# Kernel optimization log

Hardware: AMD Instinct MI355X
Metric: run time of the kernel (lower is better)

The kernel has to match this reference:

```python
import jax, jax.numpy as jnp
from jax import lax

D_MODEL = 2048
BATCH = 1
SEQ = 8192
DEPTH = 2

GRID_W = 64
CTX_LEN = 256
HEAD_DIM = 128
N_BRANCH = 4
BRANCH_W = D_MODEL // N_BRANCH
A_HEADS = BRANCH_W // HEAD_DIM
A_KV_HEADS = A_HEADS // 2
KV_W = A_KV_HEADS * HEAD_DIM
ROPE_THETA = 10000.0
ROPE_HALF = HEAD_DIM // 4
Q_BLOCK = 128
B_GROUPS = 4
B_GROUP_W = BRANCH_W // B_GROUPS
POOL_WINDOWS = (2, 4, 8, 16)
C_GROUPS = 4
C_GROUP_W = BRANCH_W // C_GROUPS
C_CHUNK = 128
D_HEADS = BRANCH_W // HEAD_DIM
NA_WIN_H = 8
NA_WIN_W = 16
FFN_HIDDEN = -(-(8 * D_MODEL) // (3 * 256)) * 256
EPS = 1e-6

A_Q0 = 0
A_K0 = A_Q0 + A_HEADS * HEAD_DIM
A_V0 = A_K0 + KV_W
A_END = A_V0 + KV_W
B0 = A_END
B_END = B0 + BRANCH_W
C_U0 = B_END
C_V0 = C_U0 + BRANCH_W
C_END = C_V0 + BRANCH_W
D_Q0 = C_END
D_K0 = D_Q0 + D_HEADS * HEAD_DIM
D_V0 = D_K0 + D_HEADS * HEAD_DIM
D_END = D_V0 + D_HEADS * HEAD_DIM
G0 = D_END
IN_COLS = G0 + N_BRANCH * D_MODEL


def _rms(x, g):
    xf = x.astype(jnp.float32)
    y = xf * lax.rsqrt(jnp.mean(xf * xf, axis=-1, keepdims=True) + EPS)
    return (y * g.astype(jnp.float32)).astype(x.dtype)


def _layernorm(x, g, b):
    xf = x.astype(jnp.float32)
    mu = jnp.mean(xf, axis=-1, keepdims=True)
    var = jnp.mean(jnp.square(xf - mu), axis=-1, keepdims=True)
    y = (xf - mu) * lax.rsqrt(var + EPS) * g.astype(jnp.float32) + b.astype(jnp.float32)
    return y.astype(x.dtype)


def _modulate(h, shift, scale):
    return h * (1.0 + scale) + shift


def _heads(a):
    return a.reshape(a.shape[:-1] + (-1, HEAD_DIM))


def _rope_tables(n):
    t = jnp.arange(n)
    row = (t // GRID_W).astype(jnp.float32)
    col = (t % GRID_W).astype(jnp.float32)
    inv = ROPE_THETA ** (-jnp.arange(ROPE_HALF, dtype=jnp.float32) / ROPE_HALF)
    ang = jnp.concatenate([row[:, None] * inv, col[:, None] * inv], axis=-1)
    return jnp.cos(ang), jnp.sin(ang)


def _apply_rope(x, cos, sin):
    b, n, h, d = x.shape
    xr = x.reshape(b, n, h, 2, 2, ROPE_HALF)
    x1, x2 = xr[..., 0, :], xr[..., 1, :]
    cs = cos.reshape(n, 2, ROPE_HALF)[None, :, None].astype(x.dtype)
    sn = sin.reshape(n, 2, ROPE_HALF)[None, :, None].astype(x.dtype)
    return jnp.stack([x1 * cs - x2 * sn, x2 * cs + x1 * sn], axis=-2).reshape(b, n, h, d)


def _block_attention(q, k, v):
    b, n, h, d = q.shape
    hkv = k.shape[2]
    g = h // hkv
    qb = q.reshape(b, n // Q_BLOCK, Q_BLOCK, hkv, g, d).transpose(1, 0, 2, 3, 4, 5)
    scale = d ** -0.5

    def one(qblk):
        s = jnp.einsum('bqkgd,bskd->bkgqs', qblk, k).astype(jnp.float32) * scale
        p = jax.nn.softmax(s, axis=-1).astype(v.dtype)
        return jnp.einsum('bkgqs,bskd->bqkgd', p, v)

    o = lax.map(one, qb)
    return o.transpose(1, 0, 2, 3, 4, 5).reshape(b, n, h * d)


def _pool_mix(p, w, scale):
    b, n, _ = p.shape
    pg = p.reshape(b, n, B_GROUPS, B_GROUP_W).astype(jnp.float32)
    cs = jnp.concatenate([jnp.zeros_like(pg[:, :1]), jnp.cumsum(pg, axis=1)], axis=1)
    t = jnp.arange(n)[:, None]
    half = jnp.array(POOL_WINDOWS, jnp.int32)[None, :] // 2
    lo = jnp.clip(t - half, 0, n)
    hi = jnp.clip(t + half, 0, n)
    gidx = jnp.arange(B_GROUPS)[None, :]
    win = cs[:, hi, gidx] - cs[:, lo, gidx]
    mean = win / (hi - lo).astype(jnp.float32)[None, :, :, None]
    dlt = (mean - pg).astype(p.dtype)
    y = jnp.einsum('bngc,gce->bnge', dlt, w).reshape(b, n, BRANCH_W)
    return y * scale


def _chunk_mlp(u, v, g, bn, ws, bs):
    b, n, _ = v.shape
    vn = _layernorm(v, g, bn).reshape(b, n // C_CHUNK, C_CHUNK, C_GROUPS, C_GROUP_W)
    mixed = jnp.einsum('gpq,bkqgc->bkpgc', ws, vn) + bs.T[None, None, :, :, None]
    return u * mixed.reshape(b, n, BRANCH_W)


def _neighbourhood_attention(q, k, v, k_ctx, v_ctx, rpb, rows):
    b, n, h, d = q.shape
    wh = min(NA_WIN_H, rows)
    qg = q.reshape(b, rows, GRID_W, h, d)
    kg = k.reshape(b, rows, GRID_W, h, d)
    vg = v.reshape(b, rows, GRID_W, h, d)
    r = jnp.arange(rows)
    r0 = jnp.clip(r - wh // 2, 0, rows - wh)
    dr_idx = r0[:, None] + jnp.arange(wh)[None, :] - r[:, None] + (NA_WIN_H - 1)
    cc = jnp.arange(GRID_W)
    c0 = jnp.clip(cc - NA_WIN_W // 2, 0, GRID_W - NA_WIN_W)
    col_idx = c0[:, None] + jnp.arange(NA_WIN_W)[None, :]
    dc_idx = col_idx - cc[:, None] + (NA_WIN_W - 1)
    rpb_cols = rpb[:, :, dc_idx]
    scale = d ** -0.5
    n_loc = wh * NA_WIN_W

    def one_row(args):
        q_row, start, dr = args
        k_rows = lax.dynamic_slice_in_dim(kg, start, wh, axis=1)
        v_rows = lax.dynamic_slice_in_dim(vg, start, wh, axis=1)
        k_win = k_rows[:, :, col_idx]
        v_win = v_rows[:, :, col_idx]
        bias = rpb_cols[:, dr].transpose(0, 2, 1, 3).astype(jnp.float32)
        s_loc = jnp.einsum('bchd,bicjhd->bhcij', q_row, k_win).astype(jnp.float32) * scale + bias
        s_ctx = jnp.einsum('bchd,blhd->bhcl', q_row, k_ctx).astype(jnp.float32) * scale
        s = jnp.concatenate([s_loc.reshape(b, h, GRID_W, n_loc), s_ctx], axis=-1)
        p = jax.nn.softmax(s, axis=-1).astype(v.dtype)
        p_loc = p[..., :n_loc].reshape(b, h, GRID_W, wh, NA_WIN_W)
        p_ctx = p[..., n_loc:]
        return (jnp.einsum('bhcij,bicjhd->bchd', p_loc, v_win)
                + jnp.einsum('bhcl,blhd->bchd', p_ctx, v_ctx))

    o = lax.map(one_row, (qg.transpose(1, 0, 2, 3, 4), r0, dr_idx))
    return o.transpose(1, 0, 2, 3, 4).reshape(b, n, h * d)


def _merge(outs, gate_logits, w_br, w_o):
    y = jnp.einsum('bnik,ikd->bnid', outs, w_br)
    gates = jax.nn.sigmoid(gate_logits.reshape(y.shape))
    return jnp.sum(gates * y, axis=2) @ w_o


def _swiglu(h, wg, wu, wd):
    return (jax.nn.silu(h @ wg) * (h @ wu)) @ wd


def setup_inputs(seed: int = 0) -> dict:
    key = jax.random.key(seed)
    ks = jax.random.split(key, 25)
    L, D = DEPTH, D_MODEL

    def nrm(k, shape, s):
        return jax.random.normal(k, shape, jnp.float32) * s

    def gain(k, shape):
        return 1.0 + 0.02 * jax.random.normal(k, shape, jnp.float32)

    return {
        'x': nrm(ks[0], (BATCH, SEQ, D), 1.0),
        'c': nrm(ks[1], (BATCH, D), 1.0),
        'ctx': nrm(ks[2], (BATCH, CTX_LEN, D), 1.0),
        'c_ctx': nrm(ks[3], (D,), 1.0),
        'ada_w': nrm(ks[4], (L, D, 6 * D), 0.5 * D ** -0.5),
        'ada_b': nrm(ks[5], (L, 6 * D), 0.01),
        'norm_pre_mix': gain(ks[6], (L, D)),
        'norm_post_mix': gain(ks[7], (L, D)),
        'norm_pre_ffn': gain(ks[8], (L, D)),
        'norm_post_ffn': gain(ks[9], (L, D)),
        'w_in': nrm(ks[10], (L, D, IN_COLS), D ** -0.5),
        'a_q_norm': gain(ks[11], (L, HEAD_DIM)),
        'a_k_norm': gain(ks[12], (L, HEAD_DIM)),
        'b_w': nrm(ks[13], (L, B_GROUPS, B_GROUP_W, B_GROUP_W), B_GROUP_W ** -0.5),
        'b_scale': gain(ks[14], (L, BRANCH_W)),
        'c_norm_g': gain(ks[15], (L, BRANCH_W)),
        'c_norm_b': nrm(ks[16], (L, BRANCH_W), 0.02),
        'c_ws': nrm(ks[17], (L, C_GROUPS, C_CHUNK, C_CHUNK), C_CHUNK ** -0.5),
        'c_bs': gain(ks[18], (L, C_GROUPS, C_CHUNK)),
        'd_rpb': nrm(ks[19], (L, D_HEADS, 2 * NA_WIN_H - 1, 2 * NA_WIN_W - 1), 0.1),
        'w_br': nrm(ks[20], (L, N_BRANCH, BRANCH_W, D), BRANCH_W ** -0.5),
        'w_o': nrm(ks[21], (L, D, D), D ** -0.5),
        'w_gate': nrm(ks[22], (L, D, FFN_HIDDEN), D ** -0.5),
        'w_up': nrm(ks[23], (L, D, FFN_HIDDEN), D ** -0.5),
        'w_down': nrm(ks[24], (L, FFN_HIDDEN, D), FFN_HIDDEN ** -0.5),
    }


def reference(x, c, ctx, c_ctx, ada_w, ada_b, norm_pre_mix, norm_post_mix, norm_pre_ffn,
              norm_post_ffn, w_in, a_q_norm, a_k_norm, b_w, b_scale, c_norm_g, c_norm_b,
              c_ws, c_bs, d_rpb, w_br, w_o, w_gate, w_up, w_down):
    n = x.shape[1]
    rows = n // GRID_W
    cos, sin = _rope_tables(n)
    xl, xc = x, ctx
    for layer in range(DEPTH):
        last = layer == DEPTH - 1
        w = w_in[layer]
        mod_l = (jax.nn.silu(c) @ ada_w[layer] + ada_b[layer])[:, None, :]
        mod_c = (jax.nn.silu(c_ctx) @ ada_w[layer] + ada_b[layer])[None, None, :]
        sh_l, sc_l, g_l, shf_l, scf_l, gf_l = jnp.split(mod_l, 6, axis=-1)
        sh_c, sc_c, g_c, shf_c, scf_c, gf_c = jnp.split(mod_c, 6, axis=-1)

        hl = _modulate(_rms(xl, norm_pre_mix[layer]), sh_l, sc_l)
        hc = _modulate(_rms(xc, norm_pre_mix[layer]), sh_c, sc_c)

        if last:
            pc_a = hc @ w[:, A_K0:A_END]
            pc_d = hc @ w[:, D_K0:D_END]
        else:
            pc = hc @ w
            pc_a = pc[..., A_K0:A_END]
            pc_d = pc[..., D_K0:D_END]
        ka_c = _rms(_heads(pc_a[..., :KV_W]), a_k_norm[layer])
        va_c = _heads(pc_a[..., KV_W:])
        kd_c = _heads(pc_d[..., :BRANCH_W])
        vd_c = _heads(pc_d[..., BRANCH_W:])

        pl = hl @ w
        qa = _apply_rope(_rms(_heads(pl[..., A_Q0:A_K0]), a_q_norm[layer]), cos, sin)
        ka = _apply_rope(_rms(_heads(pl[..., A_K0:A_V0]), a_k_norm[layer]), cos, sin)
        va = _heads(pl[..., A_V0:A_END])
# ... rest of the reference not shown
```

## Files before the change

kernel.hip:

```cpp
#include <hip/hip_runtime.h>
#include <hip/hip_cooperative_groups.h>
#include <cstdio>
#include <cstdint>
namespace cg = cooperative_groups;

#ifndef MK_COOP
#define MK_COOP 1
#endif

typedef unsigned short bf16_t;
typedef short bf16x8 __attribute__((ext_vector_type(8)));
typedef float f32x4 __attribute__((ext_vector_type(4)));
typedef unsigned u32x4 __attribute__((ext_vector_type(4)));
typedef unsigned u32x2 __attribute__((ext_vector_type(2)));

constexpr int DM = 2048, SEQ = 8192, CTXL = 256, MR = SEQ + CTXL, NIN = 12288, FF = 5632, HD = 128, GW = 64;
constexpr int A_Q0 = 0, A_K0 = 512, A_V0 = 768, B0 = 1024, C_U0 = 1536, C_V0 = 2048, D_Q0 = 2560, D_K0 = 3072, D_V0 = 3584, G0 = 4096;
constexpr float EPS = 1e-6f;
constexpr int NTHR = 512, NWAVE = 8;
constexpr int LDS_BYTES = 147456;

enum { I_X = 0, I_C, I_CTX, I_CCTX, I_ADAW, I_ADAB, I_NPRE_MIX, I_NPOST_MIX, I_NPRE_FFN, I_NPOST_FFN, I_WIN, I_AQN, I_AKN, I_BW, I_BSCALE,
       I_CNG, I_CNB, I_CWS, I_CBS, I_RPB, I_WBR, I_WO, I_WG, I_WU, I_WD, N_IN };

// ... 6 lines not shown
constexpr size_t WS_X = 264 * MiB;
constexpr size_t WS_XN = 330 * MiB;
constexpr size_t WS_PL = 363 * MiB;
constexpr size_t WS_H = WS_PL;
constexpr size_t WS_OUTS = 561 * MiB;
constexpr size_t WS_DLT = 594 * MiB;
constexpr size_t WS_MRG = 603 * MiB;
constexpr size_t WS_MRGB = 669 * MiB;
constexpr size_t WS_END = 702 * MiB;

struct Args { const float* in[N_IN]; float* out; unsigned char* ws; int ph_lo, ph_hi; };

__device__ __forceinline__ unsigned f2bf(float f) { unsigned u = __builtin_bit_cast(unsigned, f); return (u + 0x7fffu + ((u >> 16) & 1u)) >> 16; }
__device__ __forceinline__ unsigned pk2(float lo, float hi) { return f2bf(lo) | (f2bf(hi) << 16); }
__device__ __forceinline__ float bflo(unsigned w) { return __builtin_bit_cast(float, w << 16); }
__device__ __forceinline__ float bfhi(unsigned w) { return __builtin_bit_cast(float, w & 0xffff0000u); }
__device__ __forceinline__ float bf2f(bf16_t h) { return __builtin_bit_cast(float, (unsigned)h << 16); }
__device__ __forceinline__ float wave_sum(float v) {
#pragma unroll
    for (int o = 32; o >= 1; o >>= 1) v += __shfl_xor(v, o);
    return v;
}
__device__ __forceinline__ int otid() { int t = threadIdx.x; asm volatile("" : "+v"(t)); return t; }
__device__ __forceinline__ float sigmoidf_(float x) { return __builtin_amdgcn_rcpf(1.f + __expf(-x)); }
__device__ __forceinline__ float siluf_(float x) { return x * __builtin_amdgcn_rcpf(1.f + __expf(-x)); }

struct Unit { int pm, pn; };
struct Gemm { const bf16_t* A; const bf16_t* Bt; int lda, ldb, K; };
constexpr int NXCD = 8, WGM = 8;
struct StaticOrder {
    int nM, nN, nwg, G, c;
    __device__ void init(int M, int N, int G_, int c_) { nM = M / 256; nN = N / 256; nwg = nM * nN; G = G_; c = c_; }
    __device__ bool next(int i, Unit& u) const {
        const long L = (long)i * G + c; if (L >= nwg) return false;
        int wgid = (int)L; { const int q = nwg / NXCD, r = nwg % NXCD, xcd = wgid % NXCD, off = wgid / NXCD; wgid = (xcd < r ? xcd * (q + 1) : r * (q + 1) + (xcd - r) * q) + off; }
        const int nig = WGM * nN, gid = wgid / nig, fm = gid * WGM, gsz = (nM - fm) < WGM ? (nM - fm) : WGM;
        u.pm = fm + ((wgid % nig) % gsz); u.pn = (wgid % nig) / gsz; return true;
    }
    __device__ __forceinline__ void a_ready(const Unit&) const {}
    __device__ __forceinline__ void done(const Unit&) const {}
};
struct ListOrder {
    int j, n, nM, pn0;
    __device__ bool next(int i, Unit& u) const { if (i > 0 || j < 0 || j >= n) return false; u.pm = j % nM; u.pn = pn0 + j / nM; return true; }
    __device__ __forceinline__ void a_ready(const Unit&) const {}
    __device__ __forceinline__ void done(const Unit&) const {}
// ... 40 lines not shown
    bf16_t* O; int ldc; const float* scale;
    __device__ __forceinline__ void operator()(const f32x4 (&acc)[2][2][4][2], const Unit& u, int wr, int wc, int fr, int fq) const {
#pragma unroll
        for (int bj = 0; bj < 2; ++bj) {
            const int col = u.pn * 256 + bj * 128 + wc * 32 + 8 * fq;
            const f32x4 s0 = *(const f32x4*)(scale + col), s1 = *(const f32x4*)(scale + col + 4);
#pragma unroll
            for (int ai = 0; ai < 2; ++ai)
#pragma unroll
                for (int m = 0; m < 4; ++m) {
                    const int row = u.pm * 256 + ai * 128 + wr * 64 + m * 16 + fr;
                    const f32x4 v0 = acc[ai][bj][m][0] * s0, v1 = acc[ai][bj][m][1] * s1;
                    u32x4 w; w.x = pk2(v0[0], v0[1]); w.y = pk2(v0[2], v0[3]); w.z = pk2(v1[0], v1[1]); w.w = pk2(v1[2], v1[3]);
                    *(u32x4*)(O + (size_t)row * ldc + col) = w;
                }
        }
    }
};
struct EpiMerge {
    static constexpr bool PERM = true, AFTER_DRAIN = false, KHOOK = true;
    const bf16_t* PL; bf16_t* MRGB;
    __device__ __forceinline__ void khook(f32x4 (&acc)[2][2][4][2], const Unit& u, int s, int wr, int wc, int fr, int fq) const {
#pragma unroll
        for (int ai = 0; ai < 2; ++ai)
#pragma unroll
            for (int mh = 0; mh < 2; ++mh) {
                size_t off = ((size_t)(u.pm * 256 + ai * 128 + wr * 64 + mh * 32 + fr) * NIN + G0 + (s - 1) * DM + u.pn * 256 + wc * 32 + 8 * fq) * 2;
                asm volatile("" : "+v"(off));
                const char* gp = (const char*)PL + off;
                u32x4 ga[2][2], gb[2][2];
#pragma unroll
                for (int mm = 0; mm < 2; ++mm)
#pragma unroll
                    for (int bj = 0; bj < 2; ++bj) { const char* p = gp + (size_t)mm * 16 * NIN * 2 + bj * 256; ga[mm][bj] = *(const u32x4*)p; gb[mm][bj] = *(const u32x4*)(p + DM * 2); }
                __builtin_amdgcn_sched_barrier(0);
#pragma unroll
                for (int mm = 0; mm < 2; ++mm)
#pragma unroll
                    for (int bj = 0; bj < 2; ++bj) {
                        const u32x4 a_ = ga[mm][bj], b_ = gb[mm][bj];
                        f32x4& v0 = acc[ai][bj][mh * 2 + mm][0]; f32x4& v1 = acc[ai][bj][mh * 2 + mm][1];
                        v0[0] *= bflo(a_.x) * __builtin_amdgcn_rcpf(fmaxf(bflo(b_.x), 1e-30f)); v0[1] *= bfhi(a_.x) * __builtin_amdgcn_rcpf(fmaxf(bfhi(b_.x), 1e-30f));
                        v0[2] *= bflo(a_.y) * __builtin_amdgcn_rcpf(fmaxf(bflo(b_.y), 1e-30f)); v0[3] *= bfhi(a_.y) * __builtin_amdgcn_rcpf(fmaxf(bfhi(b_.y), 1e-30f));
                        v1[0] *= bflo(a_.z) * __builtin_amdgcn_rcpf(fmaxf(bflo(b_.z), 1e-30f)); v1[1] *= bfhi(a_.z) * __builtin_amdgcn_rcpf(fmaxf(bfhi(b_.z), 1e-30f));
                        v1[2] *= bflo(a_.w) * __builtin_amdgcn_rcpf(fmaxf(bflo(b_.w), 1e-30f)); v1[3] *= bfhi(a_.w) * __builtin_amdgcn_rcpf(fmaxf(bfhi(b_.w), 1e-30f));
                    }
                __builtin_amdgcn_sched_barrier(0);
            }
        asm volatile("s_waitcnt vmcnt(0)" ::: "memory");
    }
    __device__ __forceinline__ void operator()(const f32x4 (&acc)[2][2][4][2], const Unit& u, int wr, int wc, int fr, int fq) const {
#pragma unroll
        for (int ai = 0; ai < 2; ++ai)
#pragma unroll
            for (int m = 0; m < 4; ++m) {
                const int row = u.pm * 256 + ai * 128 + wr * 64 + m * 16 + fr;
#pragma unroll
                for (int bj = 0; bj < 2; ++bj) {
                    const int col = u.pn * 256 + bj * 128 + wc * 32 + 8 * fq;
                    const u32x4 gw = *(const u32x4*)(PL + (size_t)row * NIN + G0 + 3 * DM + col);
                    f32x4 v0 = acc[ai][bj][m][0], v1 = acc[ai][bj][m][1];
                    v0[0] *= bflo(gw.x); v0[1] *= bfhi(gw.x); v0[2] *= bflo(gw.y); v0[3] *= bfhi(gw.y);
                    v1[0] *= bflo(gw.z); v1[1] *= bfhi(gw.z); v1[2] *= bflo(gw.w); v1[3] *= bfhi(gw.w);
                    u32x4 w; w.x = pk2(v0[0], v0[1]); w.y = pk2(v0[2], v0[3]); w.z = pk2(v1[0], v1[1]); w.w = pk2(v1[2], v1[3]);
                    *(u32x4*)(MRGB + (size_t)row * DM + col) = w;
                }
            }
    }
};
struct EpiF32 {
    static constexpr bool PERM = true, AFTER_DRAIN = false, KHOOK = false;
    float* Y; int ldc;
    __device__ __forceinline__ void operator()(const f32x4 (&acc)[2][2][4][2], const Unit& u, int wr, int wc, int fr, int fq) const {
#pragma unroll
        for (int ai = 0; ai < 2; ++ai)
#pragma unroll
            for (int m = 0; m < 4; ++m) {
                const int row = u.pm * 256 + ai * 128 + wr * 64 + m * 16 + fr;
#pragma unroll
                for (int bj = 0; bj < 2; ++bj) {
                    const int col = u.pn * 256 + bj * 128 + wc * 32 + 8 * fq;
                    float* yp = Y + (size_t)row * ldc + col;
                    *(f32x4*)yp = acc[ai][bj][m][0]; *(f32x4*)(yp + 4) = acc[ai][bj][m][1];
                }
            }
    }
};
struct EpiAtomicF32 {
    static constexpr bool PERM = true, AFTER_DRAIN = false, KHOOK = false;
    float* Y; int ldc;
    __device__ __forceinline__ void operator()(const f32x4 (&acc)[2][2][4][2], const Unit& u, int wr, int wc, int fr, int fq) const {
#pragma unroll
        for (int ai = 0; ai < 2; ++ai)
#pragma unroll
            for (int m = 0; m < 4; ++m) {
                const int row = u.pm * 256 + ai * 128 + wr * 64 + m * 16 + fr;
#pragma unroll
                for (int bj = 0; bj < 2; ++bj) {
                    float* yp = Y + (size_t)row * ldc + u.pn * 256 + bj * 128 + wc * 32 + 8 * fq;
#pragma unroll
                    for (int e = 0; e < 4; ++e) { unsafeAtomicAdd(yp + e, acc[ai][bj][m][0][e]); unsafeAtomicAdd(yp + 4 + e, acc[ai][bj][m][1][e]); }
                }
            }
    }
};
struct EpiSwiglu {
// ... 165 lines not shown
    constexpr int PLI = I_IN + I_BR + I_O + 2 * I_G + I_D + I_B;
    unsigned char* wb = a.ws + WS_W + (size_t)l * WPL;
    if (it_hi > PLI) it_hi = PLI;
    for (int it = it_lo + widx; it < it_hi; it += nw) {
        int r = it;
        if (r < I_IN) { const int kb = r / 192, nb = r % 192; tr_item(a.in[I_WIN] + (size_t)l * DM * NIN, NIN, kb * 64, nb * 64, (bf16_t*)(wb + W_IN), DM, nb * 64, kb * 64, scr, lane); continue; } r -= I_IN;
        if (r < I_BR) { const int i = r >> 8, rr = r & 255, kb = rr >> 5, nb = rr & 31;
            tr_item(a.in[I_WBR] + (size_t)(l * 4 + i) * 512 * DM, DM, kb * 64, nb * 64, (bf16_t*)(wb + W_BR), DM, nb * 64, i * 512 + kb * 64, scr, lane); continue; } r -= I_BR;
        if (r < I_O) { const int kb = r >> 5, nb = r & 31; tr_item(a.in[I_WO] + (size_t)l * DM * DM, DM, kb * 64, nb * 64, (bf16_t*)(wb + W_O), DM, nb * 64, kb * 64, scr, lane); continue; } r -= I_O;
        if (r < I_G) { const int kb = r / 88, nb = r % 88, n0 = nb * 64; tr_item(a.in[I_WG] + (size_t)l * DM * FF, FF, kb * 64, n0, (bf16_t*)(wb + W_GU), DM, (n0 >> 7) * 256 + (n0 & 127), kb * 64, scr, lane); continue; } r -= I_G;
        if (r < I_G) { const int kb = r / 88, nb = r % 88, n0 = nb * 64; tr_item(a.in[I_WU] + (size_t)l * DM * FF, FF, kb * 64, n0, (bf16_t*)(wb + W_GU), DM, (n0 >> 7) * 256 + 128 + (n0 & 127), kb * 64, scr, lane); continue; } r -= I_G;
        if (r < I_D) { const int kb = r >> 5, nb = r & 31; tr_item(a.in[I_WD] + (size_t)l * FF * DM, DM, kb * 64, nb * 64, (bf16_t*)(wb + W_D), FF, nb * 64, kb * 64, scr, lane); continue; } r -= I_D;
        { const int g = r >> 2, kb = (r >> 1) & 1, nb = r & 1;
          tr_item(a.in[I_BW] + (size_t)(l * 4 + g) * 128 * 128, 128, kb * 64, nb * 64, (bf16_t*)(wb + W_B), 512, g * 128 + nb * 64, g * 128 + kb * 64, scr, lane); }
    }
}
__device__ __forceinline__ void phase_prologue(const Args& a, unsigned char* lds, int vcu, int G) {
    const int tid = otid(), wave = tid >> 6;
    convert_layer(a, lds, 0, vcu * NWAVE + wave, G * NWAVE);
    for (int i = vcu * NTHR + tid; i < 2 * 32768; i += G * NTHR) {
        const int l = i >> 15, j = i & 32767, n = j >> 6, kc = j & 63;
        if ((n >> 7) != (kc >> 4)) *(u32x4*)((bf16_t*)(a.ws + WS_W + (size_t)l * WPL + W_B) + (size_t)n * 512 + kc * 8) = (u32x4){0u, 0u, 0u, 0u};
    }
    float* MOD = (float*)(a.ws + WS_CTL + CTL_MOD);
    for (int it = vcu; it < 768; it += G) {
        const int l = it / 384, r = it % 384, cb = r >> 6, kc = r & 63;
        const int col = cb * 2048 + tid * 4;
        f32x4 al = {0.f, 0.f, 0.f, 0.f}, ac = {0.f, 0.f, 0.f, 0.f};
        const float* wp = a.in[I_ADAW] + ((size_t)l * DM + kc * 32) * NIN + col;
#pragma unroll 8
        for (int k = 0; k < 32; ++k) {
            const float sl = siluf_(a.in[I_C][kc * 32 + k]), sc = siluf_(a.in[I_CCTX][kc * 32 + k]);
            const f32x4 w = *(const f32x4*)(wp + (size_t)k * NIN);
            al += sl * w; ac += sc * w;
        }
        if (kc == 0) { const f32x4 b = *(const f32x4*)(a.in[I_ADAB] + (size_t)l * NIN + col); al += b; ac += b; }
        float* ml = MOD + (size_t)(l * 2 + 0) * NIN + col; float* mc = MOD + (size_t)(l * 2 + 1) * NIN + col;
#pragma unroll
        for (int e = 0; e < 4; ++e) { unsafeAtomicAdd(ml + e, al[e]); unsafeAtomicAdd(mc + e, ac[e]); }
    }
}

template <int MODE>
__device__ __forceinline__ void phase_rows(const Args& a, int vcu, int G, int nrows, const float* gpost, const float* modcur, int gate_idx,
                                           const float* gnext, const float* modnext, int sh_idx, const float* ypart = nullptr) {
    const int tid = otid(), wave = tid >> 6, lane = tid & 63;
    const int gw = vcu * NWAVE + wave, NGW = G * NWAVE;
    float* X = (float*)(a.ws + WS_X); const float* Y = (const float*)(a.ws + WS_MRG); bf16_t* XN = (bf16_t*)(a.ws + WS_XN);
    for (int row = gw; row < nrows; row += NGW) {
        const int isctx = row >= SEQ ? 1 : 0;
        f32x4 x[8];
        if (MODE == 0) {
            const float* src = isctx ? a.in[I_CTX] + (size_t)(row - SEQ) * DM : a.in[I_X] + (size_t)row * DM;
#pragma unroll
            for (int j = 0; j < 8; ++j) x[j] = *(const f32x4*)(src + 4 * lane + 256 * j);
        } else {
            f32x4 y[8]; float ss = 0.f;
#pragma unroll
            for (int j = 0; j < 8; ++j) { x[j] = *(const f32x4*)(X + (size_t)row * DM + 4 * lane + 256 * j);
                if (ypart && isctx) { const float* yp = ypart + (size_t)(row - SEQ) * DM + 4 * lane + 256 * j;
                    y[j] = (*(const f32x4*)yp + *(const f32x4*)(yp + (size_t)CTXL * DM)) + (*(const f32x4*)(yp + (size_t)2 * CTXL * DM) + *(const f32x4*)(yp + (size_t)3 * CTXL * DM)); }
                else y[j] = *(const f32x4*)(Y + (size_t)row * DM + 4 * lane + 256 * j);
                ss += (y[j][0] * y[j][0] + y[j][1] * y[j][1]) + (y[j][2] * y[j][2] + y[j][3] * y[j][3]); }
            const float rstd = 1.0f / sqrtf(wave_sum(ss) * (1.f / DM) + EPS);
            const float* gate = modcur + (size_t)isctx * NIN + gate_idx * DM;
#pragma unroll
            for (int j = 0; j < 8; ++j) { const int col = 4 * lane + 256 * j; const f32x4 gp = *(const f32x4*)(gpost + col), gt = *(const f32x4*)(gate + col);
                x[j] += gt * (y[j] * rstd * gp); }
        }
        if (MODE == 2) {
#pragma unroll
            for (int j = 0; j < 8; ++j) *(f32x4*)(a.out + (size_t)row * DM + 4 * lane + 256 * j) = x[j];
            continue;
        }
        float ss = 0.f;
#pragma unroll
        for (int j = 0; j < 8; ++j) { *(f32x4*)(X + (size_t)row * DM + 4 * lane + 256 * j) = x[j];
            ss += (x[j][0] * x[j][0] + x[j][1] * x[j][1]) + (x[j][2] * x[j][2] + x[j][3] * x[j][3]); }
        const float rstd = 1.0f / sqrtf(wave_sum(ss) * (1.f / DM) + EPS);
        const float* sh = modnext + (size_t)isctx * NIN + sh_idx * DM; const float* sc = sh + DM;
#pragma unroll
        for (int j = 0; j < 8; ++j) { const int col = 4 * lane + 256 * j; const f32x4 gn = *(const f32x4*)(gnext + col), s1 = *(const f32x4*)(sc + col), s0 = *(const f32x4*)(sh + col);
            const f32x4 h = (x[j] * rstd * gn) * (1.f + s1) + s0;
            u32x2 w; w.x = pk2(h[0], h[1]); w.y = pk2(h[2], h[3]); *(u32x2*)(XN + (size_t)row * DM + col) = w; }
    }
}

__device__ __forceinline__ void qk_prep_row(const Args& a, int layer, int row, int lane) {
    bf16_t* p = (bf16_t*)(a.ws + WS_PL) + (size_t)row * NIN;
    const int ax = lane >> 5, f = lane & 31, d1 = ax * 64 + f, d2 = d1 + 32;
    float cs = 1.f, sn = 0.f;
    if (row < SEQ) { const float pos = (float)(ax == 0 ? (row >> 6) : (row & 63)); const float inv = exp2f(-(float)f * (13.287712379549449f / 32.f)); const float ang = pos * inv; cs = cosf(ang); sn = sinf(ang); }
#pragma unroll
    for (int h = 0; h < 6; ++h) {
        const float* gn = (h < 4 ? a.in[I_AQN] : a.in[I_AKN]) + layer * HD;
        bf16_t* hp = p + h * HD;
        float x1 = bf2f(hp[d1]), x2 = bf2f(hp[d2]);
        const float rstd = 1.0f / sqrtf(wave_sum(x1 * x1 + x2 * x2) * (1.f / HD) + EPS);
        x1 = x1 * rstd * gn[d1]; x2 = x2 * rstd * gn[d2];
        hp[d1] = (bf16_t)f2bf(x1 * cs - x2 * sn); hp[d2] = (bf16_t)f2bf(x2 * cs + x1 * sn);
    }
}
__device__ __forceinline__ void dlt_row(const Args& a, int row, int lane) {
    const bf16_t* PL = (const bf16_t*)(a.ws + WS_PL); bf16_t* DLT = (bf16_t*)(a.ws + WS_DLT);
    const int base = row < SEQ ? 0 : SEQ, n = row < SEQ ? SEQ : CTXL, t = row - base, half = 1 << (lane >> 4);
    const int lo = max(t - half, 0), hi = min(t + half, n);
    float s[8];
#pragma unroll
// ... 441 lines not shown
            __builtin_amdgcn_fence(__ATOMIC_ACQUIRE, "agent");
            xb_add(&bar[XB_XGEN(b.x)], 1u);
            asm volatile("s_waitcnt vmcnt(0)" ::: "memory");
        } else {
            XB_SPIN(xb_ld(&bar[XB_XGEN(b.x)]) == gen, bar);
            __builtin_amdgcn_fence(__ATOMIC_ACQUIRE, "agent");
            asm volatile("s_waitcnt vmcnt(0)" ::: "memory");
        }
    }
    __syncthreads();
}

__device__ __forceinline__ void zero_y_ctx(unsigned char* ws, int vcu, int G) {
    f32x4* y4 = (f32x4*)((float*)(ws + WS_MRG) + (size_t)SEQ * DM);
    for (int i = vcu * NTHR + otid(); i < CTXL * DM / 4; i += G * NTHR) y4[i] = (f32x4){0.f, 0.f, 0.f, 0.f};
}
constexpr int NPHASE = 22;
constexpr int CV_A = 2500, CV_B = 7000;
__global__ void __launch_bounds__(NTHR, 2) fwd(Args a) {
    extern __shared__ __attribute__((aligned(16))) unsigned char lds[];
    const int G = gridDim.x, bx = blockIdx.x;
    const int vcu = (G % 8 == 0) ? (bx % 8) * (G / 8) + bx / 8 : bx;
    unsigned char* ws = a.ws;
    const float* MOD = (const float*)(ws + WS_CTL + CTL_MOD);
#if MK_COOP
    cg::grid_group grid = cg::this_grid();
    volatile __attribute__((address_space(3))) unsigned* MISC = (volatile __attribute__((address_space(3))) unsigned*)((__attribute__((address_space(3))) unsigned char*)lds + (LDS_BYTES - 64));
    if (threadIdx.x < 2) MISC[threadIdx.x] = 0u;
    __syncthreads();
    const XcdBarrier xbar = xcd_barrier_post((unsigned*)(ws + WS_CTL) + CW_BAR, MISC);
#define SEAM(p) do { if (lo <= (p) && (p) + 1 < hi) { if ((p) == 0) grid.sync(); else xcd_barrier(xbar); } } while (0)
#else
#define SEAM(p) do { } while (0)
#endif
    const int lo = a.ph_lo, hi = a.ph_hi;
#ifndef PHMASK
#define PHMASK 0xffffffu
#endif
#define IN(p) (lo <= (p) && (p) < hi && ((PHMASK >> ((p) < 2 ? (p) : 2 + ((p) - 2) % 10)) & 1u))
    if (IN(0)) { phase_prologue(a, lds, vcu, G); } SEAM(0);
    if (IN(1)) { phase_rows<0>(a, vcu, G, MR, nullptr, nullptr, 0, a.in[I_NPRE_MIX], MOD, 0); } SEAM(1);
    {
        constexpr int l = 0; constexpr bool last = (l == 1); const int pb = 2 + l * 10;
        unsigned char* wb = ws + WS_W + (size_t)l * WPL;
        const float* modl = MOD + (size_t)l * 2 * NIN;
        const int Mrows = last ? SEQ : MR;
        if (IN(pb + 0)) {
            Gemm g{(const bf16_t*)(ws + WS_XN), (const bf16_t*)(wb + W_IN), DM, DM, DM}; StaticOrder S; S.init(MR, NIN - 512, G, bx);
            EpiIn E{(bf16_t*)(ws + WS_PL)}; gemm_phase((PG8_LAS unsigned char*)lds, g, S, E);
        } SEAM(pb + 0);
        if (IN(pb + 1)) {
            phase_small(a, lds, vcu, G, l, last);
            Gemm g{(const bf16_t*)(ws + WS_XN), (const bf16_t*)(wb + W_IN), DM, DM, DM}; ListOrder S{vcu - 132, 2 * (Mrows / 256), Mrows / 256, 46};
            EpiIn E{(bf16_t*)(ws + WS_PL)}; gemm_phase((PG8_LAS unsigned char*)lds, g, S, E);
        } SEAM(pb + 1);
        if (IN(pb + 2)) { phase_attn_a(a, lds, vcu, G, last); } SEAM(pb + 2);
        if (IN(pb + 3)) {
            phase_combine_a(a, vcu, G);
            Gemm g{(const bf16_t*)(ws + WS_DLT), (const bf16_t*)(wb + W_B), 512, 512, 512}; StaticOrder S; S.init(Mrows, 512, G, bx);
            EpiScale E{(bf16_t*)(ws + WS_OUTS) + 512, DM, a.in[I_BSCALE] + l * 512}; gemm_phase((PG8_LAS unsigned char*)lds, g, S, E);
        } SEAM(pb + 3);
        if (IN(pb + 4)) {
            Gemm g{(const bf16_t*)(ws + WS_OUTS), (const bf16_t*)(wb + W_BR), DM, DM, DM}; StaticOrder S; S.init(Mrows, DM, G, bx);
            EpiMerge E{(const bf16_t*)(ws + WS_PL), (bf16_t*)(ws + WS_MRGB)}; gemm_phase((PG8_LAS unsigned char*)lds, g, S, E);
        } SEAM(pb + 4);
        if (IN(pb + 5)) {
            Gemm g{(const bf16_t*)(ws + WS_MRGB), (const bf16_t*)(wb + W_O), DM, DM, DM}; StaticOrder S; S.init(SEQ, DM, G, bx);
            EpiF32 E{(float*)(ws + WS_MRG), DM}; gemm_phase((PG8_LAS unsigned char*)lds, g, S, E);
            { const int kq = bx >> 3;
              Gemm g2{(const bf16_t*)(ws + WS_MRGB) + kq * 512, (const bf16_t*)(wb + W_O) + kq * 512, DM, DM, 512}; CtxSplitOrder S2{bx};
              EpiF32 E2{(float*)(ws + WS_DLT) + (size_t)kq * CTXL * DM - (size_t)SEQ * DM, DM}; gemm_phase((PG8_LAS unsigned char*)lds, g2, S2, E2); }
            if (bx >= 32) convert_layer(a, lds, 1, (bx - 32) * NWAVE + (otid() >> 6), (G - 32) * NWAVE, 0, CV_A);
        } SEAM(pb + 5);
        if (IN(pb + 6)) { phase_rows<1>(a, vcu, G, Mrows, a.in[I_NPOST_MIX] + l * DM, modl, 2, a.in[I_NPRE_FFN] + l * DM, modl, 3, (const float*)(ws + WS_DLT)); } SEAM(pb + 6);
        if (IN(pb + 7)) {
            Gemm g{(const bf16_t*)(ws + WS_XN), (const bf16_t*)(wb + W_GU), DM, DM, DM}; StaticOrder S; S.init(Mrows, 2 * FF, G, bx);
            EpiSwiglu E{(bf16_t*)(ws + WS_H)}; gemm_phase((PG8_LAS unsigned char*)lds, g, S, E);
            if (bx >= 172) convert_layer(a, lds, 1, (bx - 172) * NWAVE + (otid() >> 6), (G - 172) * NWAVE, CV_A, CV_B);
        } SEAM(pb + 7);
        if (IN(pb + 8)) {
            Gemm g{(const bf16_t*)(ws + WS_H), (const bf16_t*)(wb + W_D), FF, FF, FF}; StaticOrder S; S.init(SEQ, DM, G, bx);
            EpiF32 E{(float*)(ws + WS_MRG), DM}; gemm_phase((PG8_LAS unsigned char*)lds, g, S, E);
            { const int kq = bx >> 3;
              Gemm g2{(const bf16_t*)(ws + WS_H) + kq * 1408, (const bf16_t*)(wb + W_D) + kq * 1408, FF, FF, 1408}; CtxSplitOrder S2{bx};
              EpiF32 E2{(float*)(ws + WS_DLT) + (size_t)kq * CTXL * DM - (size_t)SEQ * DM, DM}; gemm_phase((PG8_LAS unsigned char*)lds, g2, S2, E2); }
            if (bx >= 32) convert_layer(a, lds, 1, (bx - 32) * NWAVE + (otid() >> 6), (G - 32) * NWAVE, CV_B, 1 << 30);
        } SEAM(pb + 8);
        if (IN(pb + 9)) {
            if (!last) phase_rows<1>(a, vcu, G, MR, a.in[I_NPOST_FFN] + l * DM, modl, 5, a.in[I_NPRE_MIX] + (l + 1) * DM, MOD + (size_t)(l + 1) * 2 * NIN, 0, (const float*)(ws + WS_DLT));
            else phase_rows<2>(a, vcu, G, SEQ, a.in[I_NPOST_FFN] + l * DM, modl, 5, nullptr, nullptr, 0);
        }
        if (!last) SEAM(pb + 9);
        }
    {
        constexpr int l = 1; constexpr bool last = (l == 1); const int pb = 2 + l * 10;
        unsigned char* wb = ws + WS_W + (size_t)l * WPL;
        const float* modl = MOD + (size_t)l * 2 * NIN;
        const int Mrows = last ? SEQ : MR;
        if (IN(pb + 0)) {
            Gemm g{(const bf16_t*)(ws + WS_XN), (const bf16_t*)(wb + W_IN), DM, DM, DM}; StaticOrder S; S.init(MR, NIN - 512, G, bx);
            EpiIn E{(bf16_t*)(ws + WS_PL)}; gemm_phase((PG8_LAS unsigned char*)lds, g, S, E);
        } SEAM(pb + 0);
        if (IN(pb + 1)) {
            phase_small(a, lds, vcu, G, l, last);
            Gemm g{(const bf16_t*)(ws + WS_XN), (const bf16_t*)(wb + W_IN), DM, DM, DM}; ListOrder S{vcu - 132, 2 * (Mrows / 256), Mrows / 256, 46};
            EpiIn E{(bf16_t*)(ws + WS_PL)}; gemm_phase((PG8_LAS unsigned char*)lds, g, S, E);
        } SEAM(pb + 1);
        if (IN(pb + 2)) { phase_attn_a(a, lds, vcu, G, last); } SEAM(pb + 2);
        if (IN(pb + 3)) {
            phase_combine_a(a, vcu, G);
            Gemm g{(const bf16_t*)(ws + WS_DLT), (const bf16_t*)(wb + W_B), 512, 512, 512}; StaticOrder S; S.init(Mrows, 512, G, bx);
            EpiScale E{(bf16_t*)(ws + WS_OUTS) + 512, DM, a.in[I_BSCALE] + l * 512}; gemm_phase((PG8_LAS unsigned char*)lds, g, S, E);
        } SEAM(pb + 3);
        if (IN(pb + 4)) {
            Gemm g{(const bf16_t*)(ws + WS_OUTS), (const bf16_t*)(wb + W_BR), DM, DM, DM}; StaticOrder S; S.init(Mrows, DM, G, bx);
            EpiMerge E{(const bf16_t*)(ws + WS_PL), (bf16_t*)(ws + WS_MRGB)}; gemm_phase((PG8_LAS unsigned char*)lds, g, S, E);
        } SEAM(pb + 4);
        if (IN(pb + 5)) {
            Gemm g{(const bf16_t*)(ws + WS_MRGB), (const bf16_t*)(wb + W_O), DM, DM, DM}; StaticOrder S; S.init(Mrows, DM, G, bx);
            EpiF32 E{(float*)(ws + WS_MRG), DM}; gemm_phase((PG8_LAS unsigned char*)lds, g, S, E);
        } SEAM(pb + 5);
        if (IN(pb + 6)) { phase_rows<1>(a, vcu, G, Mrows, a.in[I_NPOST_MIX] + l * DM, modl, 2, a.in[I_NPRE_FFN] + l * DM, modl, 3); } SEAM(pb + 6);
        if (IN(pb + 7)) {
            Gemm g{(const bf16_t*)(ws + WS_XN), (const bf16_t*)(wb + W_GU), DM, DM, DM}; StaticOrder S; S.init(Mrows, 2 * FF, G, bx);
            EpiSwiglu E{(bf16_t*)(ws + WS_H)}; gemm_phase((PG8_LAS unsigned char*)lds, g, S, E);
        } SEAM(pb + 7);
        if (IN(pb + 8)) {
            Gemm g{(const bf16_t*)(ws + WS_H), (const bf16_t*)(wb + W_D), FF, FF, FF}; StaticOrder S; S.init(Mrows, DM, G, bx);
            EpiF32 E{(float*)(ws + WS_MRG), DM}; gemm_phase((PG8_LAS unsigned char*)lds, g, S, E);
        } SEAM(pb + 8);
        if (IN(pb + 9)) {
            if (!last) phase_rows<1>(a, vcu, G, MR, a.in[I_NPOST_FFN] + l * DM, modl, 5, a.in[I_NPRE_MIX] + (l + 1) * DM, MOD + (size_t)(l + 1) * 2 * NIN, 0);
            else phase_rows<2>(a, vcu, G, SEQ, a.in[I_NPOST_FFN] + l * DM, modl, 5, nullptr, nullptr, 0);
        }
        if (!last) SEAM(pb + 9);
        }
#undef IN
#undef SEAM
}

extern "C" void kernel_launch(void* const* d_in, const int* in_sizes, int n_in, void* d_out, int out_size, void* d_ws, size_t ws_size, hipStream_t stream) {
    static int grid = 0;
    if (grid == 0) {
        if (n_in != N_IN || out_size != SEQ * DM || ws_size < WS_END) { fprintf(stderr, "kernel_launch: unexpected shapes (n_in %d out %d ws %zu)\n", n_in, out_size, ws_size); grid = -1; return; }
        if (hipFuncSetAttribute((const void*)fwd, hipFuncAttributeMaxDynamicSharedMemorySize, LDS_BYTES) != hipSuccess) { fprintf(stderr, "kernel_launch: hipFuncSetAttribute failed\n"); grid = -1; return; }
        int dev = 0, cus = 0, per_cu = 0;
        hipGetDevice(&dev); hipDeviceGetAttribute(&cus, hipDeviceAttributeMultiprocessorCount, dev);
        hipOccupancyMaxActiveBlocksPerMultiprocessor(&per_cu, (const void*)fwd, NTHR, LDS_BYTES);
        if (per_cu < 1) { fprintf(stderr, "kernel_launch: occupancy query says %d blocks per CU\n", per_cu); per_cu = 1; }
        (void)hipGetLastError();
        grid = cus * per_cu;
        fprintf(stderr, "kernel_launch: grid %d (cus %d x %d)\n", grid, cus, per_cu);
// ... 19 lines not shown
```

Before: 3.065 ms.

## Store GEMM outputs as bf16, use fixed-point modulation atomics, restructure row phase loads

The output-projection and down-projection GEMMs now write their results as bf16 instead of f32, which halves the traffic into and out of the row-norm phase. The adaLN modulation accumulation now uses 64-bit integer fixed-point atomics, which makes the sum deterministic. The row phase hoists per-context modulation coefficients out of the row loop and, in MODE 0, reads raw inputs without writing X back. The merge epilogue and K-hook batch their gate loads per ai block to give more memory parallelism. The cost is lower precision in the residual-update inputs and more registers held live.

```diff
diff --git a/kernel.hip b/kernel.hip
--- a/kernel.hip
+++ b/kernel.hip
@@ -52,6 +52,12 @@
     return v;
 }
 __device__ __forceinline__ int otid() { int t = threadIdx.x; asm volatile("" : "+v"(t)); return t; }
+constexpr float MOD_FX = 1099511627776.f;
+__device__ __forceinline__ float fx2f(unsigned lo, unsigned hi) { return fmaf((float)(int)hi, 0.00390625f  , (float)lo * (1.0f / 1099511627776.f)); }
+__device__ __forceinline__ f32x4 ldmod4(const long long* p) {
+    const u32x4 a = *(const u32x4*)p, b = *(const u32x4*)(p + 2);
+    return (f32x4){fx2f(a.x, a.y), fx2f(a.z, a.w), fx2f(b.x, b.y), fx2f(b.z, b.w)};
+}
 __device__ __forceinline__ float sigmoidf_(float x) { return __builtin_amdgcn_rcpf(1.f + __expf(-x)); }
 __device__ __forceinline__ float siluf_(float x) { return x * __builtin_amdgcn_rcpf(1.f + __expf(-x)); }
 
@@ -138,43 +144,50 @@
     const bf16_t* PL; bf16_t* MRGB;
     __device__ __forceinline__ void khook(f32x4 (&acc)[2][2][4][2], const Unit& u, int s, int wr, int wc, int fr, int fq) const {
 #pragma unroll
-        for (int ai = 0; ai < 2; ++ai)
-#pragma unroll
-            for (int mh = 0; mh < 2; ++mh) {
-                size_t off = ((size_t)(u.pm * 256 + ai * 128 + wr * 64 + mh * 32 + fr) * NIN + G0 + (s - 1) * DM + u.pn * 256 + wc * 32 + 8 * fq) * 2;
-                asm volatile("" : "+v"(off));
-                const char* gp = (const char*)PL + off;
-                u32x4 ga[2][2], gb[2][2];
-#pragma unroll
-                for (int mm = 0; mm < 2; ++mm)
-#pragma unroll
-                    for (int bj = 0; bj < 2; ++bj) { const char* p = gp + (size_t)mm * 16 * NIN * 2 + bj * 256; ga[mm][bj] = *(const u32x4*)p; gb[mm][bj] = *(const u32x4*)(p + DM * 2); }
-                __builtin_amdgcn_sched_barrier(0);
-#pragma unroll
-                for (int mm = 0; mm < 2; ++mm)
-#pragma unroll
-                    for (int bj = 0; bj < 2; ++bj) {
-                        const u32x4 a_ = ga[mm][bj], b_ = gb[mm][bj];
-                        f32x4& v0 = acc[ai][bj][mh * 2 + mm][0]; f32x4& v1 = acc[ai][bj][mh * 2 + mm][1];
-                        v0[0] *= bflo(a_.x) * __builtin_amdgcn_rcpf(fmaxf(bflo(b_.x), 1e-30f)); v0[1] *= bfhi(a_.x) * __builtin_amdgcn_rcpf(fmaxf(bfhi(b_.x), 1e-30f));
-                        v0[2] *= bflo(a_.y) * __builtin_amdgcn_rcpf(fmaxf(bflo(b_.y), 1e-30f)); v0[3] *= bfhi(a_.y) * __builtin_amdgcn_rcpf(fmaxf(bfhi(b_.y), 1e-30f));
-                        v1[0] *= bflo(a_.z) * __builtin_amdgcn_rcpf(fmaxf(bflo(b_.z), 1e-30f)); v1[1] *= bfhi(a_.z) * __builtin_amdgcn_rcpf(fmaxf(bfhi(b_.z), 1e-30f));
-                        v1[2] *= bflo(a_.w) * __builtin_amdgcn_rcpf(fmaxf(bflo(b_.w), 1e-30f)); v1[3] *= bfhi(a_.w) * __builtin_amdgcn_rcpf(fmaxf(bfhi(b_.w), 1e-30f));
-                    }
-                __builtin_amdgcn_sched_barrier(0);
-            }
+        for (int ai = 0; ai < 2; ++ai) {
+            size_t off = ((size_t)(u.pm * 256 + ai * 128 + wr * 64 + fr) * NIN + G0 + (s - 1) * DM + u.pn * 256 + wc * 32 + 8 * fq) * 2;
+            asm volatile("" : "+v"(off));
+            const char* gp = (const char*)PL + off;
+            u32x4 ga[4][2], gb[4][2];
+#pragma unroll
+            for (int m = 0; m < 4; ++m)
+#pragma unroll
+                for (int bj = 0; bj < 2; ++bj) { const char* p = gp + (size_t)m * 16 * NIN * 2 + bj * 256; ga[m][bj] = *(const u32x4*)p; gb[m][bj] = *(const u32x4*)(p + DM * 2); }
+            __builtin_amdgcn_sched_barrier(0);
+#pragma unroll
+            for (int m = 0; m < 4; ++m)
+#pragma unroll
+                for (int bj = 0; bj < 2; ++bj) {
+                    const u32x4 a_ = ga[m][bj], b_ = gb[m][bj];
+                    f32x4& v0 = acc[ai][bj][m][0]; f32x4& v1 = acc[ai][bj][m][1];
+                    v0[0] *= bflo(a_.x) * __builtin_amdgcn_rcpf(fmaxf(bflo(b_.x), 1e-30f)); v0[1] *= bfhi(a_.x) * __builtin_amdgcn_rcpf(fmaxf(bfhi(b_.x), 1e-30f));
+                    v0[2] *= bflo(a_.y) * __builtin_amdgcn_rcpf(fmaxf(bflo(b_.y), 1e-30f)); v0[3] *= bfhi(a_.y) * __builtin_amdgcn_rcpf(fmaxf(bfhi(b_.y), 1e-30f));
+                    v1[0] *= bflo(a_.z) * __builtin_amdgcn_rcpf(fmaxf(bflo(b_.z), 1e-30f)); v1[1] *= bfhi(a_.z) * __builtin_amdgcn_rcpf(fmaxf(bfhi(b_.z), 1e-30f));
+                    v1[2] *= bflo(a_.w) * __builtin_amdgcn_rcpf(fmaxf(bflo(b_.w), 1e-30f)); v1[3] *= bfhi(a_.w) * __builtin_amdgcn_rcpf(fmaxf(bfhi(b_.w), 1e-30f));
+                }
+            __builtin_amdgcn_sched_barrier(0);
+        }
         asm volatile("s_waitcnt vmcnt(0)" ::: "memory");
     }
     __device__ __forceinline__ void operator()(const f32x4 (&acc)[2][2][4][2], const Unit& u, int wr, int wc, int fr, int fq) const {
 #pragma unroll
-        for (int ai = 0; ai < 2; ++ai)
+        for (int ai = 0; ai < 2; ++ai) {
+            size_t off = ((size_t)(u.pm * 256 + ai * 128 + wr * 64 + fr) * NIN + G0 + 3 * DM + u.pn * 256 + wc * 32 + 8 * fq) * 2;
+            asm volatile("" : "+v"(off));
+            const char* gp = (const char*)PL + off;
+            u32x4 g3[4][2];
+#pragma unroll
+            for (int m = 0; m < 4; ++m)
+#pragma unroll
+                for (int bj = 0; bj < 2; ++bj) g3[m][bj] = *(const u32x4*)(gp + (size_t)m * 16 * NIN * 2 + bj * 256);
+            __builtin_amdgcn_sched_barrier(0);
 #pragma unroll
             for (int m = 0; m < 4; ++m) {
                 const int row = u.pm * 256 + ai * 128 + wr * 64 + m * 16 + fr;
 #pragma unroll
                 for (int bj = 0; bj < 2; ++bj) {
                     const int col = u.pn * 256 + bj * 128 + wc * 32 + 8 * fq;
-                    const u32x4 gw = *(const u32x4*)(PL + (size_t)row * NIN + G0 + 3 * DM + col);
+                    const u32x4 gw = g3[m][bj];
                     f32x4 v0 = acc[ai][bj][m][0], v1 = acc[ai][bj][m][1];
                     v0[0] *= bflo(gw.x); v0[1] *= bfhi(gw.x); v0[2] *= bflo(gw.y); v0[3] *= bfhi(gw.y);
                     v1[0] *= bflo(gw.z); v1[1] *= bfhi(gw.z); v1[2] *= bflo(gw.w); v1[3] *= bfhi(gw.w);
@@ -182,6 +195,7 @@
                     *(u32x4*)(MRGB + (size_t)row * DM + col) = w;
                 }
             }
+        }
     }
 };
 struct EpiF32 {
@@ -198,6 +212,25 @@
                     const int col = u.pn * 256 + bj * 128 + wc * 32 + 8 * fq;
                     float* yp = Y + (size_t)row * ldc + col;
                     *(f32x4*)yp = acc[ai][bj][m][0]; *(f32x4*)(yp + 4) = acc[ai][bj][m][1];
+                }
+            }
+    }
+};
+struct EpiY {
+    static constexpr bool PERM = true, AFTER_DRAIN = false, KHOOK = false;
+    bf16_t* Y; int ldc;
+    __device__ __forceinline__ void operator()(const f32x4 (&acc)[2][2][4][2], const Unit& u, int wr, int wc, int fr, int fq) const {
+#pragma unroll
+        for (int ai = 0; ai < 2; ++ai)
+#pragma unroll
+            for (int m = 0; m < 4; ++m) {
+                const int row = u.pm * 256 + ai * 128 + wr * 64 + m * 16 + fr;
+#pragma unroll
+                for (int bj = 0; bj < 2; ++bj) {
+                    const int col = u.pn * 256 + bj * 128 + wc * 32 + 8 * fq;
+                    const f32x4 v0 = acc[ai][bj][m][0], v1 = acc[ai][bj][m][1];
+                    u32x4 w; w.x = pk2(v0[0], v0[1]); w.y = pk2(v0[2], v0[3]); w.z = pk2(v1[0], v1[1]); w.w = pk2(v1[2], v1[3]);
+                    *(u32x4*)(Y + (size_t)row * ldc + col) = w;
                 }
             }
     }
@@ -409,7 +442,7 @@
         const int l = i >> 15, j = i & 32767, n = j >> 6, kc = j & 63;
         if ((n >> 7) != (kc >> 4)) *(u32x4*)((bf16_t*)(a.ws + WS_W + (size_t)l * WPL + W_B) + (size_t)n * 512 + kc * 8) = (u32x4){0u, 0u, 0u, 0u};
     }
-    float* MOD = (float*)(a.ws + WS_CTL + CTL_MOD);
+    unsigned long long* MODI = (unsigned long long*)(a.ws + WS_CTL + CTL_MOD);
     for (int it = vcu; it < 768; it += G) {
         const int l = it / 384, r = it % 384, cb = r >> 6, kc = r & 63;
         const int col = cb * 2048 + tid * 4;
@@ -422,38 +455,46 @@
             al += sl * w; ac += sc * w;
         }
         if (kc == 0) { const f32x4 b = *(const f32x4*)(a.in[I_ADAB] + (size_t)l * NIN + col); al += b; ac += b; }
-        float* ml = MOD + (size_t)(l * 2 + 0) * NIN + col; float* mc = MOD + (size_t)(l * 2 + 1) * NIN + col;
-#pragma unroll
-        for (int e = 0; e < 4; ++e) { unsafeAtomicAdd(ml + e, al[e]); unsafeAtomicAdd(mc + e, ac[e]); }
-    }
-}
-
-template <int MODE>
-__device__ __forceinline__ void phase_rows(const Args& a, int vcu, int G, int nrows, const float* gpost, const float* modcur, int gate_idx,
-                                           const float* gnext, const float* modnext, int sh_idx, const float* ypart = nullptr) {
+        unsigned long long* ml = MODI + (size_t)(l * 2 + 0) * NIN + col; unsigned long long* mc = MODI + (size_t)(l * 2 + 1) * NIN + col;
+#pragma unroll
+        for (int e = 0; e < 4; ++e) { atomicAdd(ml + e, (unsigned long long)__float2ll_rn(al[e] * MOD_FX)); atomicAdd(mc + e, (unsigned long long)__float2ll_rn(ac[e] * MOD_FX)); }
+    }
+}
+
+template <int MODE, bool XIN = false>
+__device__ __forceinline__ void phase_rows(const Args& a, int vcu, int G, int nrows, const float* gpost, const long long* modcur, int gate_idx,
+                                           const float* gnext, const long long* modnext, int sh_idx, const float* ypart = nullptr) {
     const int tid = otid(), wave = tid >> 6, lane = tid & 63;
     const int gw = vcu * NWAVE + wave, NGW = G * NWAVE;
-    float* X = (float*)(a.ws + WS_X); const float* Y = (const float*)(a.ws + WS_MRG); bf16_t* XN = (bf16_t*)(a.ws + WS_XN);
-    for (int row = gw; row < nrows; row += NGW) {
+    float* X = (float*)(a.ws + WS_X); const bf16_t* Y = (const bf16_t*)(a.ws + WS_MRG); bf16_t* XN = (bf16_t*)(a.ws + WS_XN);
+#define ROWS_LOAD(r) do { const int ic_ = (r) >= SEQ ? 1 : 0; \
+        const float* xs_ = (MODE == 0 || XIN) ? (ic_ ? a.in[I_CTX] + (size_t)((r) - SEQ) * DM : a.in[I_X] + (size_t)(r) * DM) : X + (size_t)(r) * DM; \
+        _Pragma("unroll") for (int j = 0; j < 8; ++j) nx[j] = *(const f32x4*)(xs_ + 4 * lane + 256 * j); \
+        if (MODE != 0) { _Pragma("unroll") for (int j = 0; j < 8; ++j) ny[j] = *(const u32x2*)(Y + (size_t)(r) * DM + 4 * lane + 256 * j); } } while (0)
+    int row = gw;
+    f32x4 c1[8], s0v[8]; int cur_ctx = -1;
+    for (; row < nrows; row += NGW) {
         const int isctx = row >= SEQ ? 1 : 0;
-        f32x4 x[8];
-        if (MODE == 0) {
-            const float* src = isctx ? a.in[I_CTX] + (size_t)(row - SEQ) * DM : a.in[I_X] + (size_t)row * DM;
-#pragma unroll
-            for (int j = 0; j < 8; ++j) x[j] = *(const f32x4*)(src + 4 * lane + 256 * j);
-        } else {
+        if (isctx != cur_ctx) { cur_ctx = isctx;
+            if (MODE != 2) { const long long* sh = modnext + (size_t)isctx * NIN + sh_idx * DM; const long long* sc = sh + DM;
+#pragma unroll
+                for (int j = 0; j < 8; ++j) { const int col = 4 * lane + 256 * j; c1[j] = *(const f32x4*)(gnext + col) * (1.f + ldmod4(sc + col)); s0v[j] = ldmod4(sh + col); } }
+        }
+        f32x4 nx[8]; u32x2 ny[8];
+        ROWS_LOAD(row);
+        f32x4 (&x)[8] = nx; u32x2 (&yb)[8] = ny;
+        if (MODE != 0) {
             f32x4 y[8]; float ss = 0.f;
 #pragma unroll
-            for (int j = 0; j < 8; ++j) { x[j] = *(const f32x4*)(X + (size_t)row * DM + 4 * lane + 256 * j);
+            for (int j = 0; j < 8; ++j) {
                 if (ypart && isctx) { const float* yp = ypart + (size_t)(row - SEQ) * DM + 4 * lane + 256 * j;
                     y[j] = (*(const f32x4*)yp + *(const f32x4*)(yp + (size_t)CTXL * DM)) + (*(const f32x4*)(yp + (size_t)2 * CTXL * DM) + *(const f32x4*)(yp + (size_t)3 * CTXL * DM)); }
-                else y[j] = *(const f32x4*)(Y + (size_t)row * DM + 4 * lane + 256 * j);
+                else y[j] = (f32x4){bflo(yb[j].x), bfhi(yb[j].x), bflo(yb[j].y), bfhi(yb[j].y)};
                 ss += (y[j][0] * y[j][0] + y[j][1] * y[j][1]) + (y[j][2] * y[j][2] + y[j][3] * y[j][3]); }
             const float rstd = 1.0f / sqrtf(wave_sum(ss) * (1.f / DM) + EPS);
-            const float* gate = modcur + (size_t)isctx * NIN + gate_idx * DM;
-#pragma unroll
-            for (int j = 0; j < 8; ++j) { const int col = 4 * lane + 256 * j; const f32x4 gp = *(const f32x4*)(gpost + col), gt = *(const f32x4*)(gate + col);
-                x[j] += gt * (y[j] * rstd * gp); }
+            const long long* gate = modcur + (size_t)isctx * NIN + gate_idx * DM;
+#pragma unroll
+            for (int j = 0; j < 8; ++j) { const int col = 4 * lane + 256 * j; x[j] += (ldmod4(gate + col) * *(const f32x4*)(gpost + col)) * (y[j] * rstd); }
         }
         if (MODE == 2) {
 #pragma unroll
@@ -462,15 +503,15 @@
         }
         float ss = 0.f;
 #pragma unroll
-        for (int j = 0; j < 8; ++j) { *(f32x4*)(X + (size_t)row * DM + 4 * lane + 256 * j) = x[j];
+        for (int j = 0; j < 8; ++j) { if (MODE != 0) *(f32x4*)(X + (size_t)row * DM + 4 * lane + 256 * j) = x[j];
             ss += (x[j][0] * x[j][0] + x[j][1] * x[j][1]) + (x[j][2] * x[j][2] + x[j][3] * x[j][3]); }
         const float rstd = 1.0f / sqrtf(wave_sum(ss) * (1.f / DM) + EPS);
-        const float* sh = modnext + (size_t)isctx * NIN + sh_idx * DM; const float* sc = sh + DM;
-#pragma unroll
-        for (int j = 0; j < 8; ++j) { const int col = 4 * lane + 256 * j; const f32x4 gn = *(const f32x4*)(gnext + col), s1 = *(const f32x4*)(sc + col), s0 = *(const f32x4*)(sh + col);
-            const f32x4 h = (x[j] * rstd * gn) * (1.f + s1) + s0;
+#pragma unroll
+        for (int j = 0; j < 8; ++j) { const int col = 4 * lane + 256 * j;
+            const f32x4 h = (x[j] * rstd) * c1[j] + s0v[j];
             u32x2 w; w.x = pk2(h[0], h[1]); w.y = pk2(h[2], h[3]); *(u32x2*)(XN + (size_t)row * DM + col) = w; }
     }
+#undef ROWS_LOAD
 }
 
 __device__ __forceinline__ void qk_prep_row(const Args& a, int layer, int row, int lane) {
@@ -958,7 +999,7 @@
     const int G = gridDim.x, bx = blockIdx.x;
     const int vcu = (G % 8 == 0) ? (bx % 8) * (G / 8) + bx / 8 : bx;
     unsigned char* ws = a.ws;
-    const float* MOD = (const float*)(ws + WS_CTL + CTL_MOD);
+    const long long* MOD = (const long long*)(ws + WS_CTL + CTL_MOD);
 #if MK_COOP
     cg::grid_group grid = cg::this_grid();
     volatile __attribute__((address_space(3))) unsigned* MISC = (volatile __attribute__((address_space(3))) unsigned*)((__attribute__((address_space(3))) unsigned char*)lds + (LDS_BYTES - 64));
@@ -979,7 +1020,7 @@
     {
         constexpr int l = 0; constexpr bool last = (l == 1); const int pb = 2 + l * 10;
         unsigned char* wb = ws + WS_W + (size_t)l * WPL;
-        const float* modl = MOD + (size_t)l * 2 * NIN;
+        const long long* modl = MOD + (size_t)l * 2 * NIN;
         const int Mrows = last ? SEQ : MR;
         if (IN(pb + 0)) {
             Gemm g{(const bf16_t*)(ws + WS_XN), (const bf16_t*)(wb + W_IN), DM, DM, DM}; StaticOrder S; S.init(MR, NIN - 512, G, bx);
@@ -1002,13 +1043,13 @@
         } SEAM(pb + 4);
         if (IN(pb + 5)) {
             Gemm g{(const bf16_t*)(ws + WS_MRGB), (const bf16_t*)(wb + W_O), DM, DM, DM}; StaticOrder S; S.init(SEQ, DM, G, bx);
-            EpiF32 E{(float*)(ws + WS_MRG), DM}; gemm_phase((PG8_LAS unsigned char*)lds, g, S, E);
+            EpiY E{(bf16_t*)(ws + WS_MRG), DM}; gemm_phase((PG8_LAS unsigned char*)lds, g, S, E);
             { const int kq = bx >> 3;
               Gemm g2{(const bf16_t*)(ws + WS_MRGB) + kq * 512, (const bf16_t*)(wb + W_O) + kq * 512, DM, DM, 512}; CtxSplitOrder S2{bx};
               EpiF32 E2{(float*)(ws + WS_DLT) + (size_t)kq * CTXL * DM - (size_t)SEQ * DM, DM}; gemm_phase((PG8_LAS unsigned char*)lds, g2, S2, E2); }
             if (bx >= 32) convert_layer(a, lds, 1, (bx - 32) * NWAVE + (otid() >> 6), (G - 32) * NWAVE, 0, CV_A);
         } SEAM(pb + 5);
-        if (IN(pb + 6)) { phase_rows<1>(a, vcu, G, Mrows, a.in[I_NPOST_MIX] + l * DM, modl, 2, a.in[I_NPRE_FFN] + l * DM, modl, 3, (const float*)(ws + WS_DLT)); } SEAM(pb + 6);
+        if (IN(pb + 6)) { phase_rows<1, true>(a, vcu, G, Mrows, a.in[I_NPOST_MIX] + l * DM, modl, 2, a.in[I_NPRE_FFN] + l * DM, modl, 3, (const float*)(ws + WS_DLT)); } SEAM(pb + 6);
         if (IN(pb + 7)) {
             Gemm g{(const bf16_t*)(ws + WS_XN), (const bf16_t*)(wb + W_GU), DM, DM, DM}; StaticOrder S; S.init(Mrows, 2 * FF, G, bx);
             EpiSwiglu E{(bf16_t*)(ws + WS_H)}; gemm_phase((PG8_LAS unsigned char*)lds, g, S, E);
@@ -1016,7 +1057,7 @@
         } SEAM(pb + 7);
         if (IN(pb + 8)) {
             Gemm g{(const bf16_t*)(ws + WS_H), (const bf16_t*)(wb + W_D), FF, FF, FF}; StaticOrder S; S.init(SEQ, DM, G, bx);
-            EpiF32 E{(float*)(ws + WS_MRG), DM}; gemm_phase((PG8_LAS unsigned char*)lds, g, S, E);
+            EpiY E{(bf16_t*)(ws + WS_MRG), DM}; gemm_phase((PG8_LAS unsigned char*)lds, g, S, E);
             { const int kq = bx >> 3;
               Gemm g2{(const bf16_t*)(ws + WS_H) + kq * 1408, (const bf16_t*)(wb + W_D) + kq * 1408, FF, FF, 1408}; CtxSplitOrder S2{bx};
               EpiF32 E2{(float*)(ws + WS_DLT) + (size_t)kq * CTXL * DM - (size_t)SEQ * DM, DM}; gemm_phase((PG8_LAS unsigned char*)lds, g2, S2, E2); }
@@ -1031,7 +1072,7 @@
     {
         constexpr int l = 1; constexpr bool last = (l == 1); const int pb = 2 + l * 10;
         unsigned char* wb = ws + WS_W + (size_t)l * WPL;
-        const float* modl = MOD + (size_t)l * 2 * NIN;
+        const long long* modl = MOD + (size_t)l * 2 * NIN;
         const int Mrows = last ? SEQ : MR;
         if (IN(pb + 0)) {
             Gemm g{(const bf16_t*)(ws + WS_XN), (const bf16_t*)(wb + W_IN), DM, DM, DM}; StaticOrder S; S.init(MR, NIN - 512, G, bx);
@@ -1054,7 +1095,7 @@
         } SEAM(pb + 4);
         if (IN(pb + 5)) {
             Gemm g{(const bf16_t*)(ws + WS_MRGB), (const bf16_t*)(wb + W_O), DM, DM, DM}; StaticOrder S; S.init(Mrows, DM, G, bx);
-            EpiF32 E{(float*)(ws + WS_MRG), DM}; gemm_phase((PG8_LAS unsigned char*)lds, g, S, E);
+            EpiY E{(bf16_t*)(ws + WS_MRG), DM}; gemm_phase((PG8_LAS unsigned char*)lds, g, S, E);
         } SEAM(pb + 5);
         if (IN(pb + 6)) { phase_rows<1>(a, vcu, G, Mrows, a.in[I_NPOST_MIX] + l * DM, modl, 2, a.in[I_NPRE_FFN] + l * DM, modl, 3); } SEAM(pb + 6);
         if (IN(pb + 7)) {
@@ -1063,7 +1104,7 @@
         } SEAM(pb + 7);
         if (IN(pb + 8)) {
             Gemm g{(const bf16_t*)(ws + WS_H), (const bf16_t*)(wb + W_D), FF, FF, FF}; StaticOrder S; S.init(Mrows, DM, G, bx);
-            EpiF32 E{(float*)(ws + WS_MRG), DM}; gemm_phase((PG8_LAS unsigned char*)lds, g, S, E);
+            EpiY E{(bf16_t*)(ws + WS_MRG), DM}; gemm_phase((PG8_LAS unsigned char*)lds, g, S, E);
         } SEAM(pb + 8);
         if (IN(pb + 9)) {
             if (!last) phase_rows<1>(a, vcu, G, MR, a.in[I_NPOST_FFN] + l * DM, modl, 5, a.in[I_NPRE_MIX] + (l + 1) * DM, MOD + (size_t)(l + 1) * 2 * NIN, 0);
```

Result: no change. 3.026 ms (-1.3%).
